# Kernel tuning notes

Measured on AMD Instinct MI355X. Metric: run time of the kernel, lower is better.

## Reference

```python
import math
import jax, jax.numpy as jnp
from jax import lax


D_MODEL = 1024
BATCH = 4
SEQ = 8192
DEPTH = 1

ML_WIDTH = D_MODEL
ML_HEADS = 4
ML_HEAD_DIM = ML_WIDTH // ML_HEADS
ML_CHUNK = 128
CONV_WIDTH = 5
DA_WIDTH = D_MODEL
DA_HEADS = 8
DA_V_DIM = DA_WIDTH // DA_HEADS
DA_QK_DIM = DA_V_DIM // 2
Q_BLOCK = 128
ROPE_THETA = 10000.0
NORM_EPS = 1e-6
SEG_SIZES = (ML_WIDTH,) * 5 + (4 * ML_HEADS,) + (DA_WIDTH,) * 4 + (D_MODEL,) * 2
PROJ_WIDTH = sum(SEG_SIZES)


def _split_points():
    pts, acc = [], 0
    for s in SEG_SIZES[:-1]:
        acc += s
        pts.append(acc)
    return tuple(pts)


def rmsnorm(x, g):
    xf = x.astype(jnp.float32)
    y = xf * lax.rsqrt(jnp.mean(xf * xf, axis=-1, keepdims=True) + NORM_EPS)
    return (y * g.astype(jnp.float32)).astype(x.dtype)


def centred_depthwise_conv(x, w):
    pad = CONV_WIDTH // 2
    return lax.conv_general_dilated(
        x, w[:, None, :].astype(x.dtype), window_strides=(1,), padding=[(pad, pad)],
        dimension_numbers=('NWC', 'WIO', 'NWC'), feature_group_count=x.shape[-1])


def apply_rope(t, positions):
    d = t.shape[-1]
    inv_freq = ROPE_THETA ** (-jnp.arange(0, d, 2, dtype=jnp.float32) / d)
    ang = positions.astype(jnp.float32)[..., None] * inv_freq
    cos = jnp.cos(ang)[:, :, None, None, :]
    sin = jnp.sin(ang)[:, :, None, None, :]
    tf = t.astype(jnp.float32)
    t1, t2 = tf[..., : d // 2], tf[..., d // 2:]
    return jnp.concatenate([t1 * cos - t2 * sin, t2 * cos + t1 * sin], axis=-1)


def mlstm_one_direction(q, k, v, i_pre, log_f):
    B, H, S, d = q.shape
    L = ML_CHUNK
    nc = S // L

    def chunks(t):
        return jnp.moveaxis(t.reshape(t.shape[:2] + (nc, L) + t.shape[3:]), 2, 0)

    lower = jnp.tril(jnp.ones((L, L), dtype=bool))

    def step(carry, inp):
        c_mat, n_vec, m_st = carry
        qc, kc, vc, ic, fc = inp
        b = jnp.cumsum(fc, axis=-1)
        log_d = jnp.where(lower, b[..., :, None] - b[..., None, :] + ic[..., None, :], -jnp.inf)
        log_inter = b + m_st[..., None]
        m_t = jnp.maximum(log_inter, jnp.max(log_d, axis=-1))
        w_intra = jnp.einsum('bhtd,bhsd->bhts', qc, kc) * jnp.exp(log_d - m_t[..., None])
        s_inter = jnp.exp(log_inter - m_t)
        num = (jnp.einsum('bhts,bhsd->bhtd', w_intra, vc)
               + s_inter[..., None] * jnp.einsum('bhvk,bhtk->bhtv', c_mat, qc))
        den = jnp.sum(w_intra, axis=-1) + s_inter * jnp.einsum('bhk,bhtk->bht', n_vec, qc)
        h = num / jnp.maximum(jnp.abs(den), jnp.exp(-m_t))[..., None]
        b_last = b[..., -1]
        log_w = b_last[..., None] - b + ic
        m_new = jnp.maximum(b_last + m_st, jnp.max(log_w, axis=-1))
        w_state = jnp.exp(log_w - m_new[..., None])
        decay = jnp.exp(b_last + m_st - m_new)
        c_new = decay[..., None, None] * c_mat + jnp.einsum('bhsv,bhsk->bhvk', w_state[..., None] * vc, kc)
        n_new = decay[..., None] * n_vec + jnp.einsum('bhs,bhsk->bhk', w_state, kc)
        return (c_new, n_new, m_new), h

    init = (jnp.zeros((B, H, d, d), jnp.float32), jnp.zeros((B, H, d), jnp.float32),
            jnp.zeros((B, H), jnp.float32))
    _, h = lax.scan(step, init, (chunks(q), chunks(k), chunks(v), chunks(i_pre), chunks(log_f)))
    return jnp.moveaxis(h, 0, 2).reshape(B, H, S, d)


def diff_attention(q, k, v, lam):
    B, S, H = q.shape[:3]
    nb = S // Q_BLOCK
    q_blocks = jnp.moveaxis(q.reshape((B, nb, Q_BLOCK) + q.shape[2:]), 1, 0)
    scale = DA_QK_DIM ** -0.5

    def one_block(qb):
        scores = jnp.einsum('bqhjd,bkhjd->bhjqk', qb, k) * scale
        p = jax.nn.softmax(scores, axis=-1)
        p_diff = p[:, :, 0] - lam * p[:, :, 1]
        return jnp.einsum('bhqk,bkhd->bqhd', p_diff, v)

    out = lax.map(one_block, q_blocks)
    return jnp.moveaxis(out, 0, 1).reshape(B, S, H, v.shape[-1])


def setup_inputs(seed: int = 0) -> dict:
    key = jax.random.key(seed)
    ks = jax.random.split(key, 14)
    f32 = jnp.float32
    x = jax.random.normal(ks[0], (BATCH, SEQ, D_MODEL), f32)
    positions = (jnp.arange(SEQ, dtype=jnp.int32)[None, :]
                 + jax.random.randint(ks[1], (BATCH, 1), 0, 1024, dtype=jnp.int32))
    norm_g = 1.0 + 0.02 * jax.random.normal(ks[2], (DEPTH, D_MODEL), f32)
    w_in = jax.random.normal(ks[3], (DEPTH, D_MODEL, PROJ_WIDTH), f32) * D_MODEL ** -0.5
    zeros_h = jnp.zeros((ML_HEADS,), f32)
    f_off = jnp.linspace(3.0, 6.0, ML_HEADS, dtype=f32)
    gate_offsets = jnp.stack([zeros_h, f_off, zeros_h, f_off])
    ml_gate_b = 0.1 * jax.random.normal(ks[4], (DEPTH, 4, ML_HEADS), f32) + gate_offsets[None]
    ml_conv_w = jax.random.normal(ks[5], (DEPTH, CONV_WIDTH, 2 * ML_WIDTH), f32) * CONV_WIDTH ** -0.5
    ml_norm_g = 1.0 + 0.02 * jax.random.normal(ks[6], (DEPTH, ML_HEADS, ML_HEAD_DIM), f32)
    da_lambda = 0.1 * jax.random.normal(ks[7], (DEPTH, 4, DA_QK_DIM), f32)
    da_subln_g = 1.0 + 0.02 * jax.random.normal(ks[8], (DEPTH, DA_V_DIM), f32)
    gate_b = 0.02 * jax.random.normal(ks[9], (DEPTH, 2, D_MODEL), f32)
    w_branch_a = jax.random.normal(ks[10], (DEPTH, ML_WIDTH, D_MODEL), f32) * ML_WIDTH ** -0.5
    w_branch_b = jax.random.normal(ks[11], (DEPTH, DA_WIDTH, D_MODEL), f32) * DA_WIDTH ** -0.5
    w_out = jax.random.normal(ks[12], (DEPTH, D_MODEL, D_MODEL), f32) * D_MODEL ** -0.5
    final_g = 1.0 + 0.02 * jax.random.normal(ks[13], (D_MODEL,), f32)
    return {"x": x, "positions": positions, "norm_g": norm_g, "w_in": w_in,
            "ml_gate_b": ml_gate_b, "ml_conv_w": ml_conv_w, "ml_norm_g": ml_norm_g,
            "da_lambda": da_lambda, "da_subln_g": da_subln_g, "gate_b": gate_b,
            "w_branch_a": w_branch_a, "w_branch_b": w_branch_b, "w_out": w_out,
            "final_g": final_g}


def reference(x, positions, norm_g, w_in, ml_gate_b, ml_conv_w, ml_norm_g, da_lambda,
              da_subln_g, gate_b, w_branch_a, w_branch_b, w_out, final_g):
    B, S, _ = x.shape
    f32 = jnp.float32

    def heads(t):
        return t.reshape(B, S, ML_HEADS, ML_HEAD_DIM).transpose(0, 2, 1, 3).astype(f32)

    def flip(t):
        return jnp.flip(t, axis=2)

    for layer in range(DEPTH):
        h = rmsnorm(x, norm_g[layer])
        proj = jnp.einsum('bsd,de->bse', h, w_in[layer])
        (a_q, a_k, a_v, a_o, a_z, a_g, b_q, b_k, b_v, b_z, g_a, g_b) = jnp.split(
            proj, _split_points(), axis=-1)

        qk = jax.nn.silu(centred_depthwise_conv(jnp.concatenate([a_q, a_k], axis=-1), ml_conv_w[layer]))
        mq = heads(qk[..., :ML_WIDTH])
        mk = heads(qk[..., ML_WIDTH:]) * (ML_HEAD_DIM ** -0.5)
        mv = heads(a_v)
        gates = (a_g.astype(f32).reshape(B, S, 4, ML_HEADS)
                 + ml_gate_b[layer].astype(f32)).transpose(2, 0, 3, 1)
        i_fw, lf_fw = gates[0], jax.nn.log_sigmoid(gates[1])
        i_bw, lf_bw = gates[2], jax.nn.log_sigmoid(gates[3])
        h_fw = mlstm_one_direction(mq, mk, mv, i_fw, lf_fw)
        h_bw = flip(mlstm_one_direction(flip(mq), flip(mk), flip(mv), flip(i_bw), flip(lf_bw)))
        hm = rmsnorm((h_fw + h_bw).transpose(0, 2, 1, 3), ml_norm_g[layer])
        hm = hm.reshape(B, S, ML_WIDTH).astype(x.dtype)
        y_a = hm * jax.nn.sigmoid(a_o) * jax.nn.silu(a_z)

        lambda_init = 0.8 - 0.6 * math.exp(-0.3 * layer)
        lp = da_lambda[layer].astype(f32)
        lam = jnp.exp(jnp.sum(lp[0] * lp[1])) - jnp.exp(jnp.sum(lp[2] * lp[3])) + lambda_init
        dq = apply_rope(b_q.reshape(B, S, DA_HEADS, 2, DA_QK_DIM), positions)
        dk = apply_rope(b_k.reshape(B, S, DA_HEADS, 2, DA_QK_DIM), positions)
        da_v = b_v.reshape(B, S, DA_HEADS, DA_V_DIM).astype(f32)
        att = diff_attention(dq, dk, da_v, lam)
        att = rmsnorm(att, da_subln_g[layer]) * (1.0 - lambda_init)
        y_b = att.reshape(B, S, DA_WIDTH).astype(x.dtype) * jax.nn.silu(b_z)

        gb = gate_b[layer]
        mix = (jax.nn.sigmoid(g_a + gb[0]) * jnp.einsum('bsc,cd->bsd', y_a, w_branch_a[layer])
               + jax.nn.sigmoid(g_b + gb[1]) * jnp.einsum('bsc,cd->bsd', y_b, w_branch_b[layer]))
        x = x + jnp.einsum('bsd,de->bse', mix, w_out[layer])

    return rmsnorm(x, final_g)
```

## Files before the change

### kernel.hip

```cpp
#define MK_NG 2
#include <hip/hip_runtime.h>
#include <hip/hip_cooperative_groups.h>
#include <cstdio>
#include <cstdint>
#include <math.h>
namespace cg = cooperative_groups;

constexpr int SEQ = 8192, DM = 1024, NBATCH = 4, PW = 11280;
constexpr int TOK = NBATCH * SEQ;
#ifndef MK_NG
#define MK_NG 2
#endif
constexpr int NG = MK_NG;
constexpr int NGRP = NBATCH / NG;
constexpr int TG = NG * SEQ;
constexpr int NPROJ = 11264;
constexpr int NCH = 64, CH = 128;
constexpr int NWAVES = 8, NTHR = 512;

constexpr size_t MiB = 1u << 20;
constexpr size_t WS_CTL = 0;
constexpr size_t WS_KMAX = 32768;
constexpr size_t WS_MISC = 1 * MiB;
constexpr size_t WS_WIN = 2 * MiB;
// ... 11 lines not shown
constexpr size_t WS_SGA = WS_G0 + 6 * GB, WS_SGB = WS_G0 + 7 * GB;
constexpr size_t WS_YA = WS_G0 + 8 * GB, WS_YB = WS_G0 + 9 * GB;
constexpr size_t WS_MIX = WS_G0 + 10 * GB;
constexpr size_t WS_END = WS_G0 + 11 * GB;
constexpr size_t WS_STF = WS_END;
static_assert(WS_STF + GB <= 512 * MiB, "fw states fit the 512 MiB workspace");
constexpr size_t DO_BQ = 128 * MiB - 2 * GB, DO_BK = 128 * MiB - GB;

#define LAS __attribute__((address_space(3)))
typedef unsigned short bf16_t;
typedef short bf16x8 __attribute__((ext_vector_type(8)));
typedef short s16x4 __attribute__((ext_vector_type(4)));
typedef float f32x4 __attribute__((ext_vector_type(4)));
typedef float f32x2 __attribute__((ext_vector_type(2)));
typedef float f32x16 __attribute__((ext_vector_type(16)));
typedef unsigned u32x4 __attribute__((ext_vector_type(4)));
typedef unsigned u32x2 __attribute__((ext_vector_type(2)));

__device__ __forceinline__ float bf2f(unsigned short v) { return __uint_as_float((unsigned)v << 16); }
__device__ __forceinline__ unsigned f2bf(float f) { unsigned u = __float_as_uint(f); return (u + 0x7fffu + ((u >> 16) & 1u)) >> 16; }
__device__ __forceinline__ unsigned pk2(float lo, float hi) { return f2bf(lo) | (f2bf(hi) << 16); }
__device__ __forceinline__ float fast_exp(float x) { return __builtin_amdgcn_exp2f(x * 1.4426950408889634f); }
__device__ __forceinline__ float fast_sigmoid(float x) { return __builtin_amdgcn_rcpf(1.f + fast_exp(-x)); }
__device__ __forceinline__ float fast_silu(float x) { return x * fast_sigmoid(x); }
#define SHX(v, off) __builtin_bit_cast(float, __builtin_amdgcn_ds_bpermute(((lane) ^ (off)) << 2, __builtin_bit_cast(int, (float)(v))))
#define SHUP(v, off) __builtin_bit_cast(float, __builtin_amdgcn_ds_bpermute(((lane) - (off)) << 2, __builtin_bit_cast(int, (float)(v))))
__device__ __forceinline__ float wave_sum(float v, int lane) {
#pragma unroll
    for (int o = 1; o < 64; o <<= 1) v += SHX(v, o);
    return v;
}

__device__ __forceinline__ int opaque_tid() { int t = threadIdx.x; asm volatile("" : "+v"(t)); return t; }

struct Params {
    const float* x; const int* pos; const float* norm_g; const float* w_in; const float* ml_gate_b; const float* ml_conv_w;
    const float* ml_norm_g; const float* da_lambda; const float* da_subln_g; const float* gate_b; const float* w_a; const float* w_b;
    const float* w_out; const float* final_g;
    float* out; unsigned char* ws;
    int grp; int pad;
};

namespace pg8 {
#define PG8_LAS __attribute__((address_space(3)))
typedef unsigned short bf16_t;
typedef short bf16x8 __attribute__((ext_vector_type(8)));
typedef float f32x4 __attribute__((ext_vector_type(4)));
typedef unsigned u32x4 __attribute__((ext_vector_type(4)));
constexpr int BM = 256, BK = 64, HALF = 128, HTB = HALF * BK * 2  , STAGE_BYTES = 8 * HTB, NXCD = 8, WGM = 8;

__host__ __device__ __forceinline__ int lds_byte(int r, int c) { const int st = (r >> 4) * 2 + (c >> 5), rr = r & 15, cc = c & 31, ob = rr * 64 + cc * 2; return st * 1024 + (ob ^ (((ob >> 9) & 1) << 5)); }
__host__ __device__ __forceinline__ void stage_rc(int b, int& R, int& C) { const int st = b / 1024, sb = b % 1024, swz = sb ^ (((sb >> 9) & 1) << 5); R = (st >> 1) * 16 + swz / 64; C = (st & 1) * 32 + (swz % 64) / 2; }
__host__ __device__ __forceinline__ int perm32(int rho) { const int n = rho >> 4, i = rho & 15; return 8 * (i >> 2) + 4 * n + (i & 3); }

struct Unit { int pm, pn; };
struct Gemm { const bf16_t* A; const bf16_t* Bt; int M, N, K; };

struct StaticOrder {
    int nM, nN, nwg, G, c;
    __host__ __device__ void init(int M, int N, int G_, int c_) { nM = M / BM; nN = N / BM; nwg = nM * nN; G = G_; c = c_; }
    __host__ __device__ bool next(int i, Unit& u) const {
        const long L = (long)i * G + c; if (L >= nwg) return false;
        int wgid = (int)L; { const int q = nwg / NXCD, r = nwg % NXCD, xcd = wgid % NXCD, off = wgid / NXCD; wgid = (xcd < r ? xcd * (q + 1) : r * (q + 1) + (xcd - r) * q) + off; }
        const int nig = WGM * nN, gid = wgid / nig, fm = gid * WGM, gsz = (nM - fm) < WGM ? (nM - fm) : WGM;
        u.pm = fm + ((wgid % nig) % gsz); u.pn = (wgid % nig) / gsz; return true;
    }
    __device__ __forceinline__ void a_ready(const Unit&) const {}
    __device__ __forceinline__ void done(const Unit&) const {}
};

typedef __bf16 bf16x2_t __attribute__((ext_vector_type(2)));
typedef float f32x2_t __attribute__((ext_vector_type(2)));
__device__ __forceinline__ unsigned cvt_pk_bf16(float lo, float hi) { f32x2_t v = {lo, hi}; bf16x2_t b = __builtin_convertvector(v, bf16x2_t); return __builtin_bit_cast(unsigned, b); }

__host__ __device__ __forceinline__ int proj_orig_col(int n) {
    const int pn = n >> 8, c = n & 255;
    if (pn < 12) return pn * 256 + c;
    if (pn < 20) { const int i = pn - 12; return (c < 128 ? 3072 : 4096) + i * 128 + (c & 127); }
    if (pn < 28) { const int base = pn < 24 ? 5136 : 6160, q = (pn - 20) & 3, cc = c & 127; return base + (4 * q + (cc >> 5)) * 64 + (c >= 128 ? 32 : 0) + (cc & 31); }
    return 7184 + (pn - 28) * 256 + c;
}
__device__ __forceinline__ void store8(bf16_t* p, const f32x4 v0, const f32x4 v1) {
    u32x4 w; w.x = cvt_pk_bf16(v0[0], v0[1]); w.y = cvt_pk_bf16(v0[2], v0[3]); w.z = cvt_pk_bf16(v1[0], v1[1]); w.w = cvt_pk_bf16(v1[2], v1[3]);
    __builtin_nontemporal_store(w, (u32x4*)p);
}
__device__ __forceinline__ f32x4 sig4(f32x4 v) { f32x4 r; r[0] = fast_sigmoid(v[0]); r[1] = fast_sigmoid(v[1]); r[2] = fast_sigmoid(v[2]); r[3] = fast_sigmoid(v[3]); return r; }
__device__ __forceinline__ f32x4 silu4(f32x4 v) { f32x4 r; r[0] = fast_silu(v[0]); r[1] = fast_silu(v[1]); r[2] = fast_silu(v[2]); r[3] = fast_silu(v[3]); return r; }

constexpr float QSCALE = 0.125f * 1.4426950408889634f;
struct EpiProj {
    static constexpr bool PERM = true, AFTER_DRAIN = false;
    unsigned char* ws; unsigned char* dout; const float* gate_b; int grp;
    __device__ __forceinline__ void operator()(const f32x4 (&acc)[2][2][4][2], const Unit& u, int wr, int wc, int fr, int fq) const {
        const int pn = u.pn;
        const int r0 = u.pm * 256 + wr * 64 + fr;
        const int bl = r0 >> 13, s0 = r0 & (SEQ - 1);
        const int c8 = wc * 32 + 8 * fq;
        if (pn < 12) {
            const int kind = pn >> 2, h = pn & 3;
            bf16_t* base = (bf16_t*)(ws + (kind == 0 ? WS_AQ : kind == 1 ? WS_AK : WS_AV)) + ((size_t)(bl * 4 + h) * SEQ + s0) * 256 + c8;
#pragma unroll
            for (int ai = 0; ai < 2; ++ai)
#pragma unroll
                for (int m = 0; m < 4; ++m)
#pragma unroll
                    for (int bj = 0; bj < 2; ++bj) store8(base + (size_t)(ai * 128 + m * 16) * 256 + bj * 128, acc[ai][bj][m][0], acc[ai][bj][m][1]);
        } else if (pn < 20) {
            const int i = pn - 12, h = i >> 1;
            bf16_t* base = (bf16_t*)(ws + WS_OZ) + ((size_t)(bl * 4 + h) * SEQ + s0) * 256 + (i & 1) * 128 + c8;
#pragma unroll
            for (int ai = 0; ai < 2; ++ai)
#pragma unroll
                for (int m = 0; m < 4; ++m)
                    store8(base + (size_t)(ai * 128 + m * 16) * 256, sig4(acc[ai][0][m][0]) * silu4(acc[ai][1][m][0]), sig4(acc[ai][0][m][1]) * silu4(acc[ai][1][m][1]));
        } else if (pn < 28) {
            const bool isq = pn < 24; const int q = (pn - 20) & 3, head = 2 * q + (wc >> 1), map = wc & 1;
            bf16_t* base = (bf16_t*)(dout + (isq ? DO_BQ : DO_BK)) + ((size_t)(bl * 8 + head) * SEQ + s0) * 128 + map * 64 + 8 * fq;
            float kn2 = 0.f; const int lane = fq * 16 + fr;
            const f32x4* cs = (const f32x4*)(ws + WS_CS) + ((size_t)(grp * TG + r0) * 32 + 8 * fq) / 2;
#pragma unroll
            for (int ai = 0; ai < 2; ++ai)
#pragma unroll
                for (int m = 0; m < 4; ++m) {
                    const int ro = ai * 128 + m * 16;
                    const f32x4* c4 = cs + (size_t)ro * 16;
                    f32x4 o1[2], o2[2];
#pragma unroll
                    for (int n = 0; n < 2; ++n) {
                        const f32x4 ca = c4[2 * n], cb = c4[2 * n + 1];
                        const f32x4 t1 = acc[ai][0][m][n], t2 = acc[ai][1][m][n];
                        o1[n][0] = t1[0] * ca[0] - t2[0] * ca[1]; o2[n][0] = t2[0] * ca[0] + t1[0] * ca[1];
                        o1[n][1] = t1[1] * ca[2] - t2[1] * ca[3]; o2[n][1] = t2[1] * ca[2] + t1[1] * ca[3];
                        o1[n][2] = t1[2] * cb[0] - t2[2] * cb[1]; o2[n][2] = t2[2] * cb[0] + t1[2] * cb[1];
                        o1[n][3] = t1[3] * cb[2] - t2[3] * cb[3]; o2[n][3] = t2[3] * cb[2] + t1[3] * cb[3];
                    }
                    if (isq) { o1[0] = o1[0] * QSCALE; o1[1] = o1[1] * QSCALE; o2[0] = o2[0] * QSCALE; o2[1] = o2[1] * QSCALE; }
                    else { float n2 = 0.f;
#pragma unroll
                        for (int n = 0; n < 2; ++n)
#pragma unroll
                            for (int j = 0; j < 4; ++j) n2 += o1[n][j] * o1[n][j] + o2[n][j] * o2[n][j];
                        n2 += SHX(n2, 16); n2 += SHX(n2, 32);
                        kn2 = fmaxf(kn2, n2); }
                    store8(base + (size_t)ro * 128, o1[0], o1[1]); store8(base + (size_t)ro * 128 + 32, o2[0], o2[1]);
                }
            if (!isq) {
                kn2 = fmaxf(kn2, SHX(kn2, 1)); kn2 = fmaxf(kn2, SHX(kn2, 2)); kn2 = fmaxf(kn2, SHX(kn2, 4)); kn2 = fmaxf(kn2, SHX(kn2, 8));
                if (fr == 0 && fq == 0) atomicMax((unsigned*)(ws + WS_KMAX) + ((size_t)(grp * NG + bl) * 8 + head) * 2 + map, __float_as_uint(kn2));
            }
        } else if (pn < 36) {
            const bool isz = pn >= 32; const int q = (pn - 28) & 3;
#pragma unroll
            for (int bj = 0; bj < 2; ++bj) {
                const int head = 2 * q + bj;
                bf16_t* base = (bf16_t*)(ws + (isz ? WS_SBZ : WS_BV)) + ((size_t)(bl * 8 + head) * SEQ + s0) * 128 + c8;
#pragma unroll
                for (int ai = 0; ai < 2; ++ai)
#pragma unroll
                    for (int m = 0; m < 4; ++m) {
                        f32x4 v0 = acc[ai][bj][m][0], v1 = acc[ai][bj][m][1];
                        if (isz) { v0 = silu4(v0); v1 = silu4(v1); }
                        store8(base + (size_t)(ai * 128 + m * 16) * 128, v0, v1);
                    }
            }
        } else {
            const bool isa = pn < 40; const int cb = ((pn - 36) & 3) * 256;
#pragma unroll
// ... 261 lines not shown
    pg8::EpiProj E{p.ws, (unsigned char*)p.out, p.gate_b, grp};
    pg8::gemm_phase<pg8::EpiProj, pg8::StaticOrder, true, true>(lds, g, S, E);
}

namespace att {
constexpr int KVBLK = 64;
constexpr float SCALE = 0.125f, THR = 8.f;
constexpr int SHM_V = KVBLK * 128 * 2, SHM_K = KVBLK * 128 * 2, SHM_ATTN = 2 * SHM_V + 2 * SHM_K + NWAVES * 64 * 4;
#define KSWZ(row, colB) ((row) * 256 + ((colB) ^ (((row) & 7) << 4)))
#define SBAR() __builtin_amdgcn_sched_barrier(0)
__device__ __forceinline__ int crow(int r, int hi) { return (r & 3) + 8 * (r >> 2) + 4 * hi; }
__device__ __forceinline__ unsigned cvtpk(float lo, float hi) { return pg8::cvt_pk_bf16(lo, hi); }

__device__ __forceinline__ void expHalf(f32x16& p) {
#pragma unroll
    for (int r = 0; r < 16; ++r) p[r] = __builtin_amdgcn_exp2f(p[r]);
}
__device__ __forceinline__ void packP(const f32x16& p0, const f32x16& p1, bf16x8& pa0, bf16x8& pa1, bf16x8& pa2, bf16x8& pa3) {
#define PK4(P, BASE, OUT) do { unsigned a0 = cvtpk(P[BASE + 0], P[BASE + 1]), a1 = cvtpk(P[BASE + 2], P[BASE + 3]);   \
    unsigned b0 = cvtpk(P[BASE + 4], P[BASE + 5]), b1 = cvtpk(P[BASE + 6], P[BASE + 7]);                              \
    auto r0 = __builtin_amdgcn_permlane32_swap(a0, b0, false, false); auto r1 = __builtin_amdgcn_permlane32_swap(a1, b1, false, false); \
    u32x4 w = {r0[0], r1[0], r0[1], r1[1]}; OUT = *reinterpret_cast<bf16x8*>(&w); } while (0)
    PK4(p0, 0, pa0); PK4(p0, 8, pa1); PK4(p1, 0, pa2); PK4(p1, 8, pa3);
#undef PK4
}
__device__ __forceinline__ void qkt(f32x16& p0, f32x16& p1, const char* Ks, const bf16x8* qr, float negm, int g, int r32, int hi) {
#pragma unroll
    for (int r = 0; r < 16; ++r) { p0[r] = negm; p1[r] = negm; }
#pragma unroll
    for (int d0 = 0; d0 < 4; ++d0) { const int cb = ((g * 4 + d0) * 16 + hi * 8) * 2;
        const bf16x8 b0 = *reinterpret_cast<const bf16x8*>(Ks + KSWZ(r32, cb));
        const bf16x8 b1 = *reinterpret_cast<const bf16x8*>(Ks + KSWZ(32 + r32, cb));
        p0 = __builtin_amdgcn_mfma_f32_32x32x16_bf16(b0, qr[d0], p0, 0, 0, 0);
        p1 = __builtin_amdgcn_mfma_f32_32x32x16_bf16(b1, qr[d0], p1, 0, 0, 0); }
}
__device__ __forceinline__ int v_st(int k, int c) { const int kk = (k & ~0xC) | ((k & 4) << 1) | ((k & 8) >> 1); return ((kk >> 3) * 4 + (c >> 5)) * 512 + ((kk & 7) * 32 + (c & 31)) * 2; }
__device__ __forceinline__ int v_rd_base(int lane) { return ((lane & 3) << 3) | (((lane >> 2) & 3) << 6) | (((lane >> 4) & 1) << 5) | (((lane >> 5) & 1) << 8); }
constexpr int v_rd_off(int d0, int ks, int half) { return d0 * 512 + ks * 4096 + half * 2048; }
template <int OFF> __device__ __forceinline__ s16x4 tr_read(int vb) {
    s16x4 r; asm volatile("ds_read_b64_tr_b16 %0, %1 offset:%2" : "=&v"(r) : "v"(vb), "i"(OFF) : "memory"); return r;
}
#define PV_LOAD8(R, D0) const s16x4 R##0 = tr_read<v_rd_off(D0, 0, 0)>(vb), R##1 = tr_read<v_rd_off(D0, 0, 1)>(vb), R##2 = tr_read<v_rd_off(D0, 1, 0)>(vb), R##3 = tr_read<v_rd_off(D0, 1, 1)>(vb), \
    R##4 = tr_read<v_rd_off(D0, 2, 0)>(vb), R##5 = tr_read<v_rd_off(D0, 2, 1)>(vb), R##6 = tr_read<v_rd_off(D0, 3, 0)>(vb), R##7 = tr_read<v_rd_off(D0, 3, 1)>(vb)
#define PV_PK(L, H) (bf16x8){L[0], L[1], L[2], L[3], H[0], H[1], H[2], H[3]}
#define PV_MMA4(OD, R) do { OD = __builtin_amdgcn_mfma_f32_32x32x16_bf16(pa0, PV_PK(R##0, R##1), OD, 0, 0, 0); OD = __builtin_amdgcn_mfma_f32_32x32x16_bf16(pa1, PV_PK(R##2, R##3), OD, 0, 0, 0); \
    OD = __builtin_amdgcn_mfma_f32_32x32x16_bf16(pa2, PV_PK(R##4, R##5), OD, 0, 0, 0); OD = __builtin_amdgcn_mfma_f32_32x32x16_bf16(pa3, PV_PK(R##6, R##7), OD, 0, 0, 0); } while (0)
__device__ __forceinline__ void pv_d0(f32x16* o, f32x16& lacc, int vb, bf16x8 pa0, bf16x8 pa1, bf16x8 pa2, bf16x8 pa3) {
    const bf16x8 ones = {0x3F80, 0x3F80, 0x3F80, 0x3F80, 0x3F80, 0x3F80, 0x3F80, 0x3F80};
    PV_LOAD8(a, 0); SBAR();
    lacc = __builtin_amdgcn_mfma_f32_32x32x16_bf16(pa0, ones, lacc, 0, 0, 0); lacc = __builtin_amdgcn_mfma_f32_32x32x16_bf16(pa1, ones, lacc, 0, 0, 0);
    lacc = __builtin_amdgcn_mfma_f32_32x32x16_bf16(pa2, ones, lacc, 0, 0, 0); lacc = __builtin_amdgcn_mfma_f32_32x32x16_bf16(pa3, ones, lacc, 0, 0, 0);
    SBAR(); PV_LOAD8(b, 1); asm volatile("s_waitcnt lgkmcnt(8)" ::: "memory"); SBAR(); PV_MMA4(o[0], a);
    SBAR(); PV_LOAD8(c, 2); asm volatile("s_waitcnt lgkmcnt(8)" ::: "memory"); SBAR(); PV_MMA4(o[1], b);
    SBAR(); PV_LOAD8(d, 3); asm volatile("s_waitcnt lgkmcnt(8)" ::: "memory"); SBAR(); PV_MMA4(o[2], c);
    asm volatile("s_waitcnt lgkmcnt(0)" ::: "memory"); SBAR(); PV_MMA4(o[3], d);
}
#undef PV_LOAD8
#undef PV_PK
#undef PV_MMA4

#define TR_LOAD8(R, D0) do { R##0 = tr_read<v_rd_off(D0, 0, 0)>(vb); R##1 = tr_read<v_rd_off(D0, 0, 1)>(vb); R##2 = tr_read<v_rd_off(D0, 1, 0)>(vb); R##3 = tr_read<v_rd_off(D0, 1, 1)>(vb); \
    R##4 = tr_read<v_rd_off(D0, 2, 0)>(vb); R##5 = tr_read<v_rd_off(D0, 2, 1)>(vb); R##6 = tr_read<v_rd_off(D0, 3, 0)>(vb); R##7 = tr_read<v_rd_off(D0, 3, 1)>(vb); } while (0)
#define TR_PK(L, H) (bf16x8){L[0], L[1], L[2], L[3], H[0], H[1], H[2], H[3]}
#define TR_MMA4(OD, R) do { OD = __builtin_amdgcn_mfma_f32_32x32x16_bf16(po0, TR_PK(R##0, R##1), OD, 0, 0, 0); OD = __builtin_amdgcn_mfma_f32_32x32x16_bf16(po1, TR_PK(R##2, R##3), OD, 0, 0, 0); \
    OD = __builtin_amdgcn_mfma_f32_32x32x16_bf16(po2, TR_PK(R##4, R##5), OD, 0, 0, 0); OD = __builtin_amdgcn_mfma_f32_32x32x16_bf16(po3, TR_PK(R##6, R##7), OD, 0, 0, 0); } while (0)
#define EXP8(P, B) do { _Pragma("unroll") for (int _r = 0; _r < 8; ++_r) P[(B) + _r] = __builtin_amdgcn_exp2f(P[(B) + _r]); } while (0)
#define SUM8(P, B) do { ls[0] += P[(B) + 0] + P[(B) + 4]; ls[1] += P[(B) + 1] + P[(B) + 5]; ls[2] += P[(B) + 2] + P[(B) + 6]; ls[3] += P[(B) + 3] + P[(B) + 7]; } while (0)
#define CVT4(P, B, W) do { W[0] = cvtpk(P[(B) + 0], P[(B) + 1]); W[1] = cvtpk(P[(B) + 2], P[(B) + 3]); W[2] = cvtpk(P[(B) + 4], P[(B) + 5]); W[3] = cvtpk(P[(B) + 6], P[(B) + 7]); } while (0)
#define SWAP4(W, OUT) do { auto _r0 = __builtin_amdgcn_permlane32_swap(W[0], W[2], false, false); auto _r1 = __builtin_amdgcn_permlane32_swap(W[1], W[3], false, false); \
    u32x4 _w = {_r0[0], _r1[0], _r0[1], _r1[1]}; OUT = *reinterpret_cast<bf16x8*>(&_w); } while (0)
#define WAITL0() asm volatile("s_waitcnt lgkmcnt(0)" ::: "memory")
#define TRL(R, D0, I0, I1, I2, I3) do { R##I0 = tr_read<v_rd_off(D0, I0 >> 1, I0 & 1)>(vb); R##I1 = tr_read<v_rd_off(D0, I1 >> 1, I1 & 1)>(vb); R##I2 = tr_read<v_rd_off(D0, I2 >> 1, I2 & 1)>(vb); R##I3 = tr_read<v_rd_off(D0, I3 >> 1, I3 & 1)>(vb); } while (0)
#define MMO(OD, PO, L, H) OD = __builtin_amdgcn_mfma_f32_32x32x16_bf16(PO, TR_PK(L, H), OD, 0, 0, 0)
#define EX(P, I) P[I] = __builtin_amdgcn_exp2f(P[I])
#define AD(P, I) do { ls[(I) & 3] += P[I]; asm volatile("" : "+v"(ls[(I) & 3])); } while (0)
#define CV(W, J, P, I) W[J] = cvtpk(P[I], P[(I) + 1])
#define KLD(DST, D0) do { const int _cb = ((g * 4 + (D0)) * 16 + hi * 8) * 2; DST[0] = *reinterpret_cast<const bf16x8*>(Ks + KSWZ(r32, _cb)); DST[1] = *reinterpret_cast<const bf16x8*>(Ks + KSWZ(32 + r32, _cb)); } while (0)
template <bool DO_QT, bool DO_QK, bool DO_SM, bool DO_PV, bool DK, bool DV>
__device__ __forceinline__ void step3(bf16x8 (&kc)[2][2], const bf16_t* kg, const bf16_t* vg, char* kd, char* vd, unsigned koff, unsigned voff, f32x16* o, float (&ls)[4], int vb, const char* Ks, const bf16x8* qr, float negm, int g, int r32, int hi, f32x16& c0, f32x16& c1, f32x16& n0, f32x16& n1,
                                      bf16x8 po0, bf16x8 po1, bf16x8 po2, bf16x8 po3, bf16x8& pn0, bf16x8& pn1, bf16x8& pn2, bf16x8& pn3) {
    s16x4 a0, a1, a2, a3, a4, a5, a6, a7, b0, b1, b2, b3, b4, b5, b6, b7;
    unsigned w0[4], w1[4], w2[4], w3[4];
    bf16x8 kf[2][2];
    if constexpr (DO_PV) TRL(a, 0, 0, 1, 2, 3);
    if constexpr (DO_QT) c0 = __builtin_amdgcn_mfma_f32_32x32x16_bf16(kc[0][0], qr[2], c0, 0, 0, 0);
    SBAR();
    if constexpr (DO_PV) TRL(a, 0, 4, 5, 6, 7);
    if constexpr (DO_QT) c1 = __builtin_amdgcn_mfma_f32_32x32x16_bf16(kc[0][1], qr[2], c1, 0, 0, 0);
    SBAR();
    if constexpr (DK) __builtin_amdgcn_global_load_lds((const unsigned*)(kg + koff), (LAS unsigned*)kd, 16, 0, 0);
    if constexpr (DO_QT) c0 = __builtin_amdgcn_mfma_f32_32x32x16_bf16(kc[1][0], qr[3], c0, 0, 0, 0);
    SBAR();
    if constexpr (DO_QT) c1 = __builtin_amdgcn_mfma_f32_32x32x16_bf16(kc[1][1], qr[3], c1, 0, 0, 0);
    if constexpr (DO_PV) WAITL0();
    SBAR();
    if constexpr (DO_PV) { TRL(b, 1, 0, 1, 2, 3); MMO(o[0], po0, a0, a1); } SBAR();
    if constexpr (DO_PV) { TRL(b, 1, 4, 5, 6, 7); MMO(o[0], po1, a2, a3); } SBAR();
    if constexpr (DK) __builtin_amdgcn_global_load_lds((const unsigned*)(kg + 4 * 128 + (koff ^ 32u)), (LAS unsigned*)(kd + 1024), 16, 0, 0);
    if constexpr (DO_PV) { MMO(o[0], po2, a4, a5); } SBAR();
    if constexpr (DO_PV) { MMO(o[0], po3, a6, a7); WAITL0(); } SBAR();
    if constexpr (DO_PV) { TRL(a, 2, 0, 1, 2, 3); MMO(o[1], po0, b0, b1); }
    if constexpr (DO_SM) { EX(c0, 0); EX(c0, 1); EX(c0, 2); } SBAR();
    if constexpr (DO_PV) { TRL(a, 2, 4, 5, 6, 7); MMO(o[1], po1, b2, b3); }
    if constexpr (DO_SM) { EX(c0, 3); EX(c0, 4); EX(c0, 5); AD(c0, 0); AD(c0, 1); AD(c0, 2); } SBAR();
    if constexpr (DV) __builtin_amdgcn_global_load_lds((const unsigned*)(vg + voff), (LAS unsigned*)vd, 16, 0, 0);
    if constexpr (DO_PV) { MMO(o[1], po2, b4, b5); }
    if constexpr (DO_SM) { EX(c0, 6); EX(c0, 7); EX(c0, 8); AD(c0, 3); AD(c0, 4); AD(c0, 5); } SBAR();
    if constexpr (DO_PV) { MMO(o[1], po3, b6, b7); }
    if constexpr (DO_SM) { EX(c0, 9); EX(c0, 10); EX(c0, 11); AD(c0, 6); AD(c0, 7); AD(c0, 8); }
    if constexpr (DO_PV) WAITL0();
    SBAR();
    if constexpr (DO_PV) { TRL(b, 3, 0, 1, 2, 3); MMO(o[2], po0, a0, a1); }
    if constexpr (DO_SM) { EX(c0, 12); EX(c0, 13); EX(c0, 14); AD(c0, 9); AD(c0, 10); AD(c0, 11); } SBAR();
    if constexpr (DO_PV) { TRL(b, 3, 4, 5, 6, 7); MMO(o[2], po1, a2, a3); }
    if constexpr (DO_SM) { EX(c0, 15); EX(c1, 0); EX(c1, 1); AD(c0, 12); AD(c0, 13); AD(c0, 14); } SBAR();
    if constexpr (DV) __builtin_amdgcn_global_load_lds((const unsigned*)(vg + 64 + voff), (LAS unsigned*)(vd + 1024), 16, 0, 0);
    if constexpr (DO_PV) { MMO(o[2], po2, a4, a5); }
    if constexpr (DO_SM) { EX(c1, 2); EX(c1, 3); EX(c1, 4); AD(c0, 15); AD(c1, 0); AD(c1, 1); } SBAR();
    if constexpr (DO_PV) { MMO(o[2], po3, a6, a7); }
    if constexpr (DO_SM) { EX(c1, 5); EX(c1, 6); EX(c1, 7); AD(c1, 2); AD(c1, 3); AD(c1, 4); }
    if constexpr (DO_PV) WAITL0();
    SBAR();
    if constexpr (DO_QK) KLD(kf[0], 0);
    if constexpr (DO_PV) { MMO(o[3], po0, b0, b1); }
    if constexpr (DO_SM) { EX(c1, 8); EX(c1, 9); EX(c1, 10); AD(c1, 5); AD(c1, 6); AD(c1, 7); CV(w0, 0, c0, 0); CV(w0, 1, c0, 2); } SBAR();
    if constexpr (DO_QK) KLD(kf[1], 1);
    if constexpr (DO_PV) { MMO(o[3], po1, b2, b3); }
    if constexpr (DO_SM) { EX(c1, 11); EX(c1, 12); EX(c1, 13); AD(c1, 8); AD(c1, 9); AD(c1, 10); CV(w0, 2, c0, 4); CV(w0, 3, c0, 6); } SBAR();
    if constexpr (DO_PV) { MMO(o[3], po2, b4, b5); }
    if constexpr (DO_SM) { EX(c1, 14); EX(c1, 15); AD(c1, 11); AD(c1, 12); AD(c1, 13); CV(w1, 0, c0, 8); CV(w1, 1, c0, 10); } SBAR();
    if constexpr (DO_PV) { MMO(o[3], po3, b6, b7); }
    if constexpr (DO_SM) { AD(c1, 14); AD(c1, 15); CV(w1, 2, c0, 12); CV(w1, 3, c0, 14); } SBAR();
    if constexpr (DO_QK) {
#pragma unroll
        for (int r = 0; r < 16; ++r) { n0[r] = negm; n1[r] = negm; }
        KLD(kc[0], 2); n0 = __builtin_amdgcn_mfma_f32_32x32x16_bf16(kf[0][0], qr[0], n0, 0, 0, 0); }
    if constexpr (DO_SM) { CV(w2, 0, c1, 0); CV(w2, 1, c1, 2); } SBAR();
    if constexpr (DO_QK) { KLD(kc[1], 3); n1 = __builtin_amdgcn_mfma_f32_32x32x16_bf16(kf[0][1], qr[0], n1, 0, 0, 0); }
    if constexpr (DO_SM) { CV(w2, 2, c1, 4); CV(w2, 3, c1, 6); } SBAR();
    if constexpr (DO_QK) n0 = __builtin_amdgcn_mfma_f32_32x32x16_bf16(kf[1][0], qr[1], n0, 0, 0, 0);
    if constexpr (DO_SM) { CV(w3, 0, c1, 8); CV(w3, 1, c1, 10); } SBAR();
    if constexpr (DO_QK) n1 = __builtin_amdgcn_mfma_f32_32x32x16_bf16(kf[1][1], qr[1], n1, 0, 0, 0);
    if constexpr (DO_SM) { CV(w3, 2, c1, 12); CV(w3, 3, c1, 14); }
    if constexpr (DO_SM) { u32x4 t0 = {w0[0], w0[1], w0[2], w0[3]}, t1 = {w1[0], w1[1], w1[2], w1[3]}, t2 = {w2[0], w2[1], w2[2], w2[3]}, t3 = {w3[0], w3[1], w3[2], w3[3]};
        pn0 = *reinterpret_cast<bf16x8*>(&t0); pn1 = *reinterpret_cast<bf16x8*>(&t1); pn2 = *reinterpret_cast<bf16x8*>(&t2); pn3 = *reinterpret_cast<bf16x8*>(&t3); }
    SBAR();
}

__device__ __forceinline__ void attn_unit(const Params& p, int grp, int bh, int q0, char* lds) {
    const bf16_t* __restrict__ Qh; const bf16_t* __restrict__ Kh; const bf16_t* __restrict__ Vh; const float* __restrict__ k2;
    { const size_t ho = (size_t)bh * SEQ * 128;
      Qh = (const bf16_t*)((const unsigned char*)p.out + DO_BQ) + ho; Kh = (const bf16_t*)((const unsigned char*)p.out + DO_BK) + ho; Vh = (const bf16_t*)(p.ws + WS_BV) + ho;
      k2 = (const float*)(p.ws + WS_KMAX) + ((size_t)grp * NG * 8 + bh) * 2; }
    constexpr int LDK = 128;
    const int tid = opaque_tid(), wid = tid >> 6, lane = tid & 63, r32 = lane & 31, hi = lane >> 5, g = wid >> 2, wq = wid & 3;
    char* V_lds = lds; char* K_lds = lds + 2 * SHM_V;
    f32x16 o[4] = {}; float ls[4] = {0.f, 0.f, 0.f, 0.f}; bf16x8 qr[4];
    const bf16_t* Qw = Qh + (size_t)(q0 + wq * 32 + r32) * 128 + g * 64 + hi * 8;
#pragma unroll
    for (int d0 = 0; d0 < 4; ++d0) qr[d0] = *reinterpret_cast<const bf16x8*>(Qw + d0 * 16);
    float negm;
    { float ss = 0.f;
#pragma unroll
      for (int d0 = 0; d0 < 4; ++d0)
#pragma unroll
          for (int e = 0; e < 8; ++e) { const float q = bf2f((unsigned short)qr[d0][e]); ss = fmaf(q, q, ss); }
      auto rr = __builtin_amdgcn_permlane32_swap(__float_as_uint(ss), __float_as_uint(ss), false, false);
      ss = __uint_as_float(rr[0]) + __uint_as_float(rr[1]);
      negm = -sqrtf(ss * k2[g]); }
    const int vb0 = (int)(uintptr_t)V_lds + v_rd_base(lane);
    const int widu = __builtin_amdgcn_readfirstlane(wid);
    unsigned koff, voff;
    { const int a = widu * 2048 + lane * 16;
      const int row = a >> 8, colB = (a & 255) ^ ((row & 7) << 4); koff = (unsigned)(row * LDK + (colB >> 1));
      const int sub = a >> 9, kk = (sub >> 2) * 8 + ((a & 511) >> 6), k = kk, c = (sub & 3) * 32 + ((a & 63) >> 1); voff = (unsigned)(k * LDK + c); }
#define DMA_K(slot, k0) do { __builtin_amdgcn_global_load_lds((const unsigned*)(Kh + (size_t)(k0) * LDK + koff), (LAS unsigned*)(K_lds + (slot) * SHM_K + widu * 2048), 16, 0, 0); \
    __builtin_amdgcn_global_load_lds((const unsigned*)(Kh + (size_t)(k0) * LDK + 4 * LDK + (koff ^ 32u)), (LAS unsigned*)(K_lds + (slot) * SHM_K + widu * 2048 + 1024), 16, 0, 0); } while (0)
#define DMA_V(slot, k0) do { __builtin_amdgcn_global_load_lds((const unsigned*)(Vh + (size_t)(k0) * LDK + voff), (LAS unsigned*)(V_lds + (slot) * SHM_V + widu * 2048), 16, 0, 0); \
    __builtin_amdgcn_global_load_lds((const unsigned*)(Vh + (size_t)(k0) * LDK + 64 + voff), (LAS unsigned*)(V_lds + (slot) * SHM_V + widu * 2048 + 1024), 16, 0, 0); } while (0)
#define SWAIT() asm volatile("s_waitcnt vmcnt(0)" ::: "memory")
    f32x16 sA0, sA1, sB0, sB1; bf16x8 pX0, pX1, pX2, pX3, pY0, pY1, pY2, pY3; constexpr int NT = SEQ / KVBLK;
#define STEP(QT, QK, SM, PV, DK, DV, KT, VT, VS, KS, C0, C1, N0, N1, PO, PN) step3<QT, QK, SM, PV, DK, DV>(kc, Kh + (size_t)(KT) * (KVBLK * LDK), Vh + (size_t)(VT) * (KVBLK * LDK), \
        K_lds + ((KT) & 1) * SHM_K + widu * 2048, V_lds + ((VT) & 1) * SHM_V + widu * 2048, koff, voff, o, ls, vb0 + (VS) * SHM_V, K_lds + (KS) * SHM_K, qr, negm, g, r32, hi, C0, C1, N0, N1, PO##0, PO##1, PO##2, PO##3, PN##0, PN##1, PN##2, PN##3)
    bf16x8 kc[2][2];
    DMA_K(0, 0); DMA_K(1, KVBLK); DMA_V(0, 0); SWAIT(); __syncthreads();
    STEP(false, true, false, false, false, false, 0, 0, 0, 0, sB0, sB1, sA0, sA1, pY, pX);
    __syncthreads();
    DMA_K(0, 2 * KVBLK);
    STEP(true, true, true, false, false, false, 0, 0, 0, 1, sA0, sA1, sB0, sB1, pY, pX);
    SWAIT(); __syncthreads();
    for (int n = 1; n + 1 < NT; n += 2) {
        STEP(true, true, true, true, true, true, n + 2, n, 0, 0, sB0, sB1, sA0, sA1, pX, pY);
        SWAIT(); __syncthreads();
        const int kt = n + 3 < NT ? n + 3 : NT - 2;
        STEP(true, true, true, true, true, true, kt, n + 1, 1, 1, sA0, sA1, sB0, sB1, pY, pX);
        SWAIT(); __syncthreads();
    }
    STEP(true, false, true, true, false, true, 0, NT - 1, 0, 0, sB0, sB1, sA0, sA1, pX, pY);
    SWAIT(); __syncthreads();
    STEP(false, false, false, true, false, false, 0, 0, 1, 0, sA0, sA1, sB0, sB1, pY, pX);
    int bh2 = bh; asm volatile("" : "+s"(bh2));
    const bf16_t* __restrict__ Zh = (const bf16_t*)(p.ws + WS_SBZ) + (size_t)bh2 * SEQ * 128;
    bf16_t* __restrict__ Yrow0 = (bf16_t*)(p.ws + WS_YB) + (size_t)(bh2 >> 3) * SEQ * 1024 + (bh2 & 7) * 128;
    const float* __restrict__ subg = p.da_subln_g; const float* __restrict__ lamp = (const float*)(p.ws + WS_MISC);
    float rli[16];
    { float lt = (ls[0] + ls[1]) + (ls[2] + ls[3]);
      auto rr = __builtin_amdgcn_permlane32_swap(__float_as_uint(lt), __float_as_uint(lt), false, false);
      lt = __builtin_amdgcn_rcpf(__uint_as_float(rr[0]) + __uint_as_float(rr[1]));
#pragma unroll
      for (int r = 0; r < 16; ++r) rli[r] = __uint_as_float((unsigned)__builtin_amdgcn_ds_bpermute(crow(r, hi) * 4, (int)__float_as_uint(lt))); }
    __syncthreads();
    float* X = (float*)lds;
    if (g == 1) {
        const float lam = *lamp;
// ... 641 lines not shown
```

Before: 3.268 ms.

## Pipeline V transpose reads with fine-grained lgkmcnt waits in attention step

Restructures the attention inner step so the LDS transpose reads of V are issued further ahead, with partial lgkmcnt waits before each PV MFMA instead of full drains. This is meant to overlap LDS latency with MFMA work and avoid stalls at the WAITL0 points. It also switches the projection epilogue's bf16 stores from nontemporal to regular stores, which changes cache behaviour for the outputs. The hand-counted wait values depend on the exact LDS op ordering and could be wrong if the compiler reorders or inserts other LDS ops, and holding more reads in flight raises register pressure.

```diff
diff --git a/kernel.hip b/kernel.hip
--- a/kernel.hip
+++ b/kernel.hip
@@ -117,7 +117,7 @@
 }
 __device__ __forceinline__ void store8(bf16_t* p, const f32x4 v0, const f32x4 v1) {
     u32x4 w; w.x = cvt_pk_bf16(v0[0], v0[1]); w.y = cvt_pk_bf16(v0[2], v0[3]); w.z = cvt_pk_bf16(v1[0], v1[1]); w.w = cvt_pk_bf16(v1[2], v1[3]);
-    __builtin_nontemporal_store(w, (u32x4*)p);
+    *(u32x4*)p = w;
 }
 __device__ __forceinline__ f32x4 sig4(f32x4 v) { f32x4 r; r[0] = fast_sigmoid(v[0]); r[1] = fast_sigmoid(v[1]); r[2] = fast_sigmoid(v[2]); r[3] = fast_sigmoid(v[3]); return r; }
 __device__ __forceinline__ f32x4 silu4(f32x4 v) { f32x4 r; r[0] = fast_silu(v[0]); r[1] = fast_silu(v[1]); r[2] = fast_silu(v[2]); r[3] = fast_silu(v[3]); return r; }
@@ -545,54 +545,55 @@
     s16x4 a0, a1, a2, a3, a4, a5, a6, a7, b0, b1, b2, b3, b4, b5, b6, b7;
     unsigned w0[4], w1[4], w2[4], w3[4];
     bf16x8 kf[2][2];
+#define TR2(R, D0, I0, I1) do { R##I0 = tr_read<v_rd_off(D0, I0 >> 1, I0 & 1)>(vb); R##I1 = tr_read<v_rd_off(D0, I1 >> 1, I1 & 1)>(vb); } while (0)
+#define WAITL(N) asm volatile("s_waitcnt lgkmcnt(" #N ")" ::: "memory")
     if constexpr (DO_PV) TRL(a, 0, 0, 1, 2, 3);
     if constexpr (DO_QT) c0 = __builtin_amdgcn_mfma_f32_32x32x16_bf16(kc[0][0], qr[2], c0, 0, 0, 0);
     SBAR();
     if constexpr (DO_PV) TRL(a, 0, 4, 5, 6, 7);
     if constexpr (DO_QT) c1 = __builtin_amdgcn_mfma_f32_32x32x16_bf16(kc[0][1], qr[2], c1, 0, 0, 0);
     SBAR();
+    if constexpr (DO_PV) TRL(b, 1, 0, 1, 2, 3);
     if constexpr (DK) __builtin_amdgcn_global_load_lds((const unsigned*)(kg + koff), (LAS unsigned*)kd, 16, 0, 0);
     if constexpr (DO_QT) c0 = __builtin_amdgcn_mfma_f32_32x32x16_bf16(kc[1][0], qr[3], c0, 0, 0, 0);
     SBAR();
+    if constexpr (DO_PV) TRL(b, 1, 4, 5, 6, 7);
     if constexpr (DO_QT) c1 = __builtin_amdgcn_mfma_f32_32x32x16_bf16(kc[1][1], qr[3], c1, 0, 0, 0);
-    if constexpr (DO_PV) WAITL0();
     SBAR();
-    if constexpr (DO_PV) { TRL(b, 1, 0, 1, 2, 3); MMO(o[0], po0, a0, a1); } SBAR();
-    if constexpr (DO_PV) { TRL(b, 1, 4, 5, 6, 7); MMO(o[0], po1, a2, a3); } SBAR();
+    if constexpr (DO_PV) { WAITL(14); SBAR(); MMO(o[0], po0, a0, a1); TR2(a, 2, 0, 1); } SBAR();
+    if constexpr (DO_PV) { WAITL(14); SBAR(); MMO(o[0], po1, a2, a3); TR2(a, 2, 2, 3); } SBAR();
     if constexpr (DK) __builtin_amdgcn_global_load_lds((const unsigned*)(kg + 4 * 128 + (koff ^ 32u)), (LAS unsigned*)(kd + 1024), 16, 0, 0);
-    if constexpr (DO_PV) { MMO(o[0], po2, a4, a5); } SBAR();
-    if constexpr (DO_PV) { MMO(o[0], po3, a6, a7); WAITL0(); } SBAR();
-    if constexpr (DO_PV) { TRL(a, 2, 0, 1, 2, 3); MMO(o[1], po0, b0, b1); }
+    if constexpr (DO_PV) { WAITL(14); SBAR(); MMO(o[0], po2, a4, a5); TR2(a, 2, 4, 5); } SBAR();
+    if constexpr (DO_PV) { WAITL(14); SBAR(); MMO(o[0], po3, a6, a7); TR2(a, 2, 6, 7); } SBAR();
+    if constexpr (DO_PV) { WAITL(14); SBAR(); MMO(o[1], po0, b0, b1); TR2(b, 3, 0, 1); }
     if constexpr (DO_SM) { EX(c0, 0); EX(c0, 1); EX(c0, 2); } SBAR();
-    if constexpr (DO_PV) { TRL(a, 2, 4, 5, 6, 7); MMO(o[1], po1, b2, b3); }
+    if constexpr (DO_PV) { WAITL(14); SBAR(); MMO(o[1], po1, b2, b3); TR2(b, 3, 2, 3); }
     if constexpr (DO_SM) { EX(c0, 3); EX(c0, 4); EX(c0, 5); AD(c0, 0); AD(c0, 1); AD(c0, 2); } SBAR();
     if constexpr (DV) __builtin_amdgcn_global_load_lds((const unsigned*)(vg + voff), (LAS unsigned*)vd, 16, 0, 0);
-    if constexpr (DO_PV) { MMO(o[1], po2, b4, b5); }
+    if constexpr (DO_PV) { WAITL(14); SBAR(); MMO(o[1], po2, b4, b5); TR2(b, 3, 4, 5); }
     if constexpr (DO_SM) { EX(c0, 6); EX(c0, 7); EX(c0, 8); AD(c0, 3); AD(c0, 4); AD(c0, 5); } SBAR();
-    if constexpr (DO_PV) { MMO(o[1], po3, b6, b7); }
+    if constexpr (DO_PV) { WAITL(14); SBAR(); MMO(o[1], po3, b6, b7); TR2(b, 3, 6, 7); }
     if constexpr (DO_SM) { EX(c0, 9); EX(c0, 10); EX(c0, 11); AD(c0, 6); AD(c0, 7); AD(c0, 8); }
-    if constexpr (DO_PV) WAITL0();
     SBAR();
-    if constexpr (DO_PV) { TRL(b, 3, 0, 1, 2, 3); MMO(o[2], po0, a0, a1); }
+    if constexpr (DO_PV) { WAITL(14); SBAR(); MMO(o[2], po0, a0, a1); }
     if constexpr (DO_SM) { EX(c0, 12); EX(c0, 13); EX(c0, 14); AD(c0, 9); AD(c0, 10); AD(c0, 11); } SBAR();
-    if constexpr (DO_PV) { TRL(b, 3, 4, 5, 6, 7); MMO(o[2], po1, a2, a3); }
+    if constexpr (DO_PV) { WAITL(12); SBAR(); MMO(o[2], po1, a2, a3); }
     if constexpr (DO_SM) { EX(c0, 15); EX(c1, 0); EX(c1, 1); AD(c0, 12); AD(c0, 13); AD(c0, 14); } SBAR();
     if constexpr (DV) __builtin_amdgcn_global_load_lds((const unsigned*)(vg + 64 + voff), (LAS unsigned*)(vd + 1024), 16, 0, 0);
-    if constexpr (DO_PV) { MMO(o[2], po2, a4, a5); }
+    if constexpr (DO_PV) { WAITL(10); SBAR(); MMO(o[2], po2, a4, a5); }
     if constexpr (DO_SM) { EX(c1, 2); EX(c1, 3); EX(c1, 4); AD(c0, 15); AD(c1, 0); AD(c1, 1); } SBAR();
-    if constexpr (DO_PV) { MMO(o[2], po3, a6, a7); }
+    if constexpr (DO_PV) { WAITL(8); SBAR(); MMO(o[2], po3, a6, a7); }
     if constexpr (DO_SM) { EX(c1, 5); EX(c1, 6); EX(c1, 7); AD(c1, 2); AD(c1, 3); AD(c1, 4); }
-    if constexpr (DO_PV) WAITL0();
     SBAR();
+    if constexpr (DO_PV) { WAITL(6); SBAR(); MMO(o[3], po0, b0, b1); }
     if constexpr (DO_QK) KLD(kf[0], 0);
-    if constexpr (DO_PV) { MMO(o[3], po0, b0, b1); }
     if constexpr (DO_SM) { EX(c1, 8); EX(c1, 9); EX(c1, 10); AD(c1, 5); AD(c1, 6); AD(c1, 7); CV(w0, 0, c0, 0); CV(w0, 1, c0, 2); } SBAR();
+    if constexpr (DO_PV) { WAITL(4); SBAR(); MMO(o[3], po1, b2, b3); }
     if constexpr (DO_QK) KLD(kf[1], 1);
-    if constexpr (DO_PV) { MMO(o[3], po1, b2, b3); }
     if constexpr (DO_SM) { EX(c1, 11); EX(c1, 12); EX(c1, 13); AD(c1, 8); AD(c1, 9); AD(c1, 10); CV(w0, 2, c0, 4); CV(w0, 3, c0, 6); } SBAR();
-    if constexpr (DO_PV) { MMO(o[3], po2, b4, b5); }
+    if constexpr (DO_PV) { WAITL(2); SBAR(); MMO(o[3], po2, b4, b5); }
     if constexpr (DO_SM) { EX(c1, 14); EX(c1, 15); AD(c1, 11); AD(c1, 12); AD(c1, 13); CV(w1, 0, c0, 8); CV(w1, 1, c0, 10); } SBAR();
-    if constexpr (DO_PV) { MMO(o[3], po3, b6, b7); }
+    if constexpr (DO_PV) { WAITL(0); SBAR(); MMO(o[3], po3, b6, b7); }
     if constexpr (DO_SM) { AD(c1, 14); AD(c1, 15); CV(w1, 2, c0, 12); CV(w1, 3, c0, 14); } SBAR();
     if constexpr (DO_QK) {
 #pragma unroll
```

Result: faster. 3.152 ms (median of 3 runs) (-3.6%).
